# Kernel optimization log

Hardware: AMD Instinct MI355X
Metric: run time of the kernel (lower is better)

Reference implementation:

```python
import jax, jax.numpy as jnp
from jax import lax
import numpy as np

D_MODEL = 1024
BATCH = 8
SEQ = 2048
DEPTH = 4

HEAD_DIM = 64
D_MIX = D_MODEL
A_HEADS = 4
B_HEADS = 4
C_GROUPS = 4
D_GROUPS = 4
A_W = A_HEADS * HEAD_DIM
B_W = B_HEADS * HEAD_DIM
C_W = C_GROUPS * HEAD_DIM
D_W = D_GROUPS * HEAD_DIM
N_NSA_KV = 6
CMP_LEN = 32
CMP_STRIDE = 16
CMP_HIDDEN = 256
SEL_BLOCK = 64
SEL_TOPK = 16
SEL_Q_CHUNK = 64
WIN = 512
FORCE = 1e4
DILATED_PAIRS = ((128, 1), (512, 4), (2048, 16))
BAND_BLOCK = 128
POOL_SIZES = (2, 4, 8, 16)
SG_CHUNK = 128
RMS_EPS = 1e-6
LN_EPS = 1e-5
NEG = -1e30
SPLITS = (A_W, N_NSA_KV * HEAD_DIM, 3 * A_HEADS, A_W, 3 * B_W, B_W, C_W, C_W, 2 * D_W, D_W)
D_IN = A_W + N_NSA_KV * HEAD_DIM + 3 * A_HEADS + A_W + 3 * B_W + B_W + C_W + C_W + 2 * D_W + D_W


def rmsnorm(x, g):
    xf = x.astype(jnp.float32)
    y = xf * lax.rsqrt(jnp.mean(xf * xf, axis=-1, keepdims=True) + RMS_EPS)
    return (y * g.astype(jnp.float32)).astype(x.dtype)


def banded_attention(q, k, v, max_dist):
    Bn, H, L, Dh = q.shape
    Hk = k.shape[1]
    rep = H // Hk
    blk = BAND_BLOCK
    n_prev = -(-max_dist // blk)
    nb = -(-L // blk)
    Lp = nb * blk
    pad = Lp - L
    q = jnp.pad(q, ((0, 0), (0, 0), (0, pad), (0, 0)))
    k = jnp.pad(k, ((0, 0), (0, 0), (n_prev * blk, pad), (0, 0)))
    v = jnp.pad(v, ((0, 0), (0, 0), (n_prev * blk, pad), (0, 0)))
    qb = q.reshape(Bn, Hk, rep, nb, blk, Dh)
    kb = k.reshape(Bn, Hk, nb + n_prev, blk, Dh)
    vb = v.reshape(Bn, Hk, nb + n_prev, blk, Dh)
    kw = jnp.concatenate([kb[:, :, r:r + nb] for r in range(n_prev + 1)], axis=3)
    vw = jnp.concatenate([vb[:, :, r:r + nb] for r in range(n_prev + 1)], axis=3)
    s = jnp.einsum('bgrnqd,bgnkd->bgrnqk', qb, kw).astype(jnp.float32) * (Dh ** -0.5)
    qpos = jnp.arange(nb)[:, None, None] * blk + jnp.arange(blk)[None, :, None]
    kpos = jnp.arange(nb)[:, None, None] * blk + jnp.arange((n_prev + 1) * blk)[None, None, :] - n_prev * blk
    dist = qpos - kpos
    mask = (dist >= 0) & (dist <= max_dist) & (kpos >= 0)
    s = jnp.where(mask, s, NEG)
    lse = jax.nn.logsumexp(s, axis=-1)
    p = jnp.exp(s - lse[..., None])
    o = jnp.einsum('bgrnqk,bgnkd->bgrnqd', p.astype(vw.dtype), vw)
    o = o.reshape(Bn, H, Lp, Dh)[:, :, :L]
    lse = lse.reshape(Bn, H, Lp)[:, :, :L]
    return o, lse


def nsa_mixer(q, kv, gates, pe_cmp, w_cmp1, w_cmp2):
    Bn, S, H, Dh = q.shape
    scale = Dh ** -0.5
    t = jnp.arange(S)
    n_cmp = (S - CMP_LEN) // CMP_STRIDE + 1
    cidx = jnp.arange(n_cmp)[:, None] * CMP_STRIDE + jnp.arange(CMP_LEN)[None, :]
    kvc = kv[:, :, 0:2][:, cidx] + pe_cmp.transpose(1, 0, 2)
    flat = kvc.transpose(0, 1, 3, 2, 4).reshape(Bn, n_cmp, 2, CMP_LEN * Dh)
    hid = jax.nn.gelu(jnp.einsum('bnjf,jfh->bnjh', flat, w_cmp1))
    comp = jnp.einsum('bnjh,jhd->bnjd', hid, w_cmp2)
    k_c, v_c = comp[:, :, 0], comp[:, :, 1]
    s_c = jnp.einsum('bshd,bnd->bhsn', q, k_c).astype(jnp.float32) * scale
    valid_c = cidx[:, -1][None, :] <= t[:, None]
    p_c = jax.nn.softmax(jnp.where(valid_c, s_c, NEG), axis=-1) * valid_c
    o_cmp = jnp.einsum('bhsn,bnd->bshd', p_c.astype(v_c.dtype), v_c)
    n_slc = S // SEL_BLOCK
    cmp_start = jnp.arange(n_cmp) * CMP_STRIDE
    sel_start = jnp.arange(n_slc) * SEL_BLOCK
    overlap = ((cmp_start[:, None] < sel_start[None, :] + SEL_BLOCK)
               & (cmp_start[:, None] + CMP_LEN > sel_start[None, :])).astype(jnp.float32)
    imp = jnp.einsum('bhsn,nj->bsj', p_c, overlap)
    cur = t // SEL_BLOCK
    j = jnp.arange(n_slc)
    forced = (j[None, :] == 0) | (j[None, :] == cur[:, None]) | (j[None, :] == cur[:, None] - 1)
    valid_s = j[None, :] <= cur[:, None]
    imp = jnp.where(forced, FORCE, jnp.where(valid_s, imp, -FORCE))
    k_top = min(SEL_TOPK, n_slc)
    _, sel_idx = lax.top_k(imp, k_top)
    kb = kv[:, :, 2].reshape(Bn, n_slc, SEL_BLOCK, Dh)
    vb = kv[:, :, 3].reshape(Bn, n_slc, SEL_BLOCK, Dh)
    nq = S // SEL_Q_CHUNK
    qc = q.reshape(Bn, nq, SEL_Q_CHUNK, H, Dh).transpose(1, 0, 2, 3, 4)
    ic = sel_idx.reshape(Bn, nq, SEL_Q_CHUNK, k_top).transpose(1, 0, 2, 3)
    tc = t.reshape(nq, SEL_Q_CHUNK)

    def sel_chunk(args):
        qq, ii, tt = args
        kg = jax.vmap(lambda a, b: a[b])(kb, ii)
        vg = jax.vmap(lambda a, b: a[b])(vb, ii)
        kpos = ii[..., None] * SEL_BLOCK + jnp.arange(SEL_BLOCK)
        ok = kpos <= tt[None, :, None, None]
        s = jnp.einsum('bchd,bckld->bhckl', qq, kg).astype(jnp.float32) * scale
        s = jnp.where(ok[:, None], s, NEG).reshape(Bn, H, SEL_Q_CHUNK, k_top * SEL_BLOCK)
        p = jax.nn.softmax(s, axis=-1)
        return jnp.einsum('bhcn,bcnd->bchd', p.astype(vg.dtype),
                          vg.reshape(Bn, SEL_Q_CHUNK, k_top * SEL_BLOCK, Dh))

    o_slc = lax.map(sel_chunk, (qc, ic, tc))
    o_slc = o_slc.transpose(1, 0, 2, 3, 4).reshape(Bn, S, H, Dh)
    o_win, _ = banded_attention(q.transpose(0, 2, 1, 3), kv[:, :, 4][:, None], kv[:, :, 5][:, None], WIN - 1)
    o_win = o_win.transpose(0, 2, 1, 3)
    g = jax.nn.sigmoid(gates.astype(jnp.float32))[..., None]
    o = (g[:, :, 0] * o_cmp.astype(jnp.float32) + g[:, :, 1] * o_slc.astype(jnp.float32)
         + g[:, :, 2] * o_win.astype(jnp.float32))
    return o.reshape(Bn, S, H * Dh)


def dilated_mixer(q, k, v):
    Bn, H, S, Dh = q.shape
    outs, lses = [], []
    for window, dil in DILATED_PAIRS:
        L = S // dil

        def by_stride(a):
            return a.reshape(Bn, H, L, dil, Dh).transpose(0, 1, 3, 2, 4).reshape(Bn, H * dil, L, Dh)

        o, lse = banded_attention(by_stride(q), by_stride(k), by_stride(v), window // dil)
        outs.append(o.reshape(Bn, H, dil, L, Dh).transpose(0, 1, 3, 2, 4).reshape(Bn, H, S, Dh))
        lses.append(lse.reshape(Bn, H, dil, L).transpose(0, 1, 3, 2).reshape(Bn, H, S))
    w = jax.nn.softmax(jnp.stack(lses, axis=0), axis=0)
    o = jnp.sum(w[..., None] * jnp.stack(outs, axis=0).astype(jnp.float32), axis=0)
    return o.transpose(0, 2, 1, 3).reshape(Bn, S, H * Dh)


def pool_mixer(c, w_pool, pool_scale):
    Bn, S, _ = c.shape
    cf = c.astype(jnp.float32).reshape(Bn, S, C_GROUPS, HEAD_DIM)
    cs = jnp.pad(jnp.cumsum(cf, axis=1), ((0, 0), (1, 0), (0, 0), (0, 0)))
    t = jnp.arange(S)
    outs = []
    for g, w in enumerate(POOL_SIZES):
        lo = jnp.maximum(t + 1 - w, 0)
        win_sum = cs[:, 1:, g] - cs[:, lo, g]
        cnt = (t + 1 - lo).astype(jnp.float32)
        outs.append(win_sum / cnt[None, :, None] - cf[:, :, g])
    pooled = jnp.stack(outs, axis=2)
    mixed = jnp.einsum('bsgc,gcd->bsgd', pooled, w_pool.astype(jnp.float32))
    return mixed.reshape(Bn, S, C_W) * pool_scale.astype(jnp.float32)


def spatial_gating(uv, ln_g, ln_b, w_sp, b_sp):
    Bn, S, _ = uv.shape
    u, v = jnp.split(uv, 2, axis=-1)
    vf = v.astype(jnp.float32)
    mu = jnp.mean(vf, axis=-1, keepdims=True)
    var = jnp.mean(jnp.square(vf - mu), axis=-1, keepdims=True)
    vn = (vf - mu) * lax.rsqrt(var + LN_EPS) * ln_g.astype(jnp.float32) + ln_b.astype(jnp.float32)
    nc = S // SG_CHUNK
    vn = vn.reshape(Bn, nc, SG_CHUNK, D_GROUPS, HEAD_DIM)
    w = w_sp.astype(jnp.float32) * jnp.tril(jnp.ones((SG_CHUNK, SG_CHUNK), jnp.float32))
    z = jnp.einsum('gij,bnjgc->bnigc', w, vn) + b_sp.astype(jnp.float32).T[None, None, :, :, None]
    return u.astype(jnp.float32) * z.reshape(Bn, S, D_W)


def hybrid_layer(x, g_pre, w_in, pe_cmp, w_cmp1, w_cmp2, w_pool, pool_scale,
                 sg_ln_g, sg_ln_b, w_sp, b_sp, w_out, g_post):
    Bn, S, _ = x.shape
    h = rmsnorm(x, g_pre)
    proj = h @ w_in
    split_points = np.cumsum(np.array(SPLITS))[:-1].tolist()
    a_q, a_kv, a_g, a_z, b_qkv, b_z, c_in, c_z, d_uv, d_z = jnp.split(proj, split_points, axis=-1)
    y_a = nsa_mixer(a_q.reshape(Bn, S, A_HEADS, HEAD_DIM), a_kv.reshape(Bn, S, N_NSA_KV, HEAD_DIM),
                    a_g.reshape(Bn, S, 3, A_HEADS), pe_cmp, w_cmp1, w_cmp2)
    bqkv = b_qkv.reshape(Bn, S, 3, B_HEADS, HEAD_DIM).transpose(2, 0, 3, 1, 4)
    y_b = dilated_mixer(bqkv[0], bqkv[1], bqkv[2])
    y_c = pool_mixer(c_in, w_pool, pool_scale)
    y_d = spatial_gating(d_uv, sg_ln_g, sg_ln_b, w_sp, b_sp)
    y = jnp.concatenate([
        (y_a * jax.nn.silu(a_z.astype(jnp.float32))).astype(x.dtype),
        (y_b * jax.nn.silu(b_z.astype(jnp.float32))).astype(x.dtype),
        (y_c * jax.nn.silu(c_z.astype(jnp.float32))).astype(x.dtype),
        (y_d * jax.nn.silu(d_z.astype(jnp.float32))).astype(x.dtype),
    ], axis=-1)
    out = y @ w_out
    return x + rmsnorm(out, g_post)


def setup_inputs(seed: int = 0) -> dict:
    key = jax.random.key(seed)
    ks = jax.random.split(key, 16)
    f32 = jnp.float32
    n = lambda k, shape: jax.random.normal(k, shape, f32)
    return {
        "x": n(ks[0], (BATCH, SEQ, D_MODEL)),
        "g_pre": 1.0 + 0.1 * n(ks[1], (DEPTH, D_MODEL)),
        "w_in": n(ks[2], (DEPTH, D_MODEL, D_IN)) * D_MODEL ** -0.5,
        "pe_cmp": 0.2 * n(ks[3], (DEPTH, 2, CMP_LEN, HEAD_DIM)),
        "w_cmp1": n(ks[4], (DEPTH, 2, CMP_LEN * HEAD_DIM, CMP_HIDDEN)) * (CMP_LEN * HEAD_DIM) ** -0.5,
        "w_cmp2": n(ks[5], (DEPTH, 2, CMP_HIDDEN, HEAD_DIM)) * CMP_HIDDEN ** -0.5,
        "w_pool": n(ks[6], (DEPTH, C_GROUPS, HEAD_DIM, HEAD_DIM)) * HEAD_DIM ** -0.5,
        "pool_scale": 1.0 + 0.1 * n(ks[7], (DEPTH, C_W)),
        "sg_ln_g": 1.0 + 0.1 * n(ks[8], (DEPTH, D_W)),
        "sg_ln_b": 0.02 * n(ks[9], (DEPTH, D_W)),
        "w_sp": n(ks[10], (DEPTH, D_GROUPS, SG_CHUNK, SG_CHUNK)) * SG_CHUNK ** -0.5,
        "b_sp": 1.0 + 0.1 * n(ks[11], (DEPTH, D_GROUPS, SG_CHUNK)),
        "w_out": n(ks[12], (DEPTH, D_MIX, D_MODEL)) * D_MIX ** -0.5,
        "g_post": 1.0 + 0.1 * n(ks[13], (DEPTH, D_MODEL)),
    }


def reference(x, g_pre, w_in, pe_cmp, w_cmp1, w_cmp2, w_pool, pool_scale,
              sg_ln_g, sg_ln_b, w_sp, b_sp, w_out, g_post):
    for l in range(DEPTH):
        x = hybrid_layer(x, g_pre[l], w_in[l], pe_cmp[l], w_cmp1[l], w_cmp2[l], w_pool[l], pool_scale[l],
                         sg_ln_g[l], sg_ln_b[l], w_sp[l], b_sp[l], w_out[l], g_post[l])
    return x
```

## Files before the change

kernel.hip:

```cpp
#include <hip/hip_runtime.h>
#include <hip/hip_cooperative_groups.h>
#include <cstdio>
namespace cg = cooperative_groups;

typedef unsigned short u16;
using bf16x8 = __attribute__((ext_vector_type(8))) short;
using s16x4 = __attribute__((ext_vector_type(4))) short;
using f32x16 = __attribute__((ext_vector_type(16))) float;
using f32x4 = __attribute__((ext_vector_type(4))) float;
using u32x4 = __attribute__((ext_vector_type(4))) unsigned;
using u32x2 = __attribute__((ext_vector_type(2))) unsigned;
typedef short v4i16_t __attribute__((ext_vector_type(4)));
#define DI __device__ __forceinline__
#define MFMA(a, b, c) __builtin_amdgcn_mfma_f32_32x32x16_bf16((a), (b), (c), 0, 0, 0)

constexpr int T_ = 16384, S_ = 2048, NP = 3328;
constexpr float C2 = 0.125f * 1.4426950408889634f;
constexpr float NEGB = -1e30f;

constexpr int C_AQ = 0, C_KCMP = 256, C_KSLC = 384, C_VSLC = 448, C_KWIN = 512, C_VWIN = 576, C_AZ = 640;
constexpr int C_BQ = 896, C_BK = 1152, C_BV = 1408, C_BZ = 1664, C_CIN = 1920, C_CZ = 2176, C_DU = 2432, C_DV = 2688, C_DZ = 2944, C_AG = 3200;

constexpr size_t al(size_t x) { return (x + 255) & ~(size_t)255; }
constexpr size_t OFF_WIN = 0;
constexpr size_t OFF_WOUT = OFF_WIN + al((size_t)4 * NP * 1024 * 2);
constexpr size_t OFF_W1 = OFF_WOUT + al((size_t)4 * 1024 * 1024 * 2);
constexpr size_t OFF_W2 = OFF_W1 + al((size_t)4 * 2 * 256 * 2048 * 2);
constexpr size_t OFF_XB = OFF_W2 + al((size_t)4 * 2 * 64 * 256 * 2);
constexpr size_t OFF_RN = OFF_XB + al((size_t)T_ * 1024 * 2);
constexpr size_t OFF_PROJ = OFF_RN + al((size_t)T_ * 4);
constexpr size_t OFF_SSQ = OFF_PROJ + al((size_t)T_ * NP * 2);
constexpr size_t OFF_KC = OFF_SSQ + al((size_t)T_ * 16 * 4);
constexpr size_t OFF_VCT = OFF_KC + al((size_t)8 * 128 * 64 * 2);
constexpr size_t OFF_OWIN = OFF_VCT + al((size_t)8 * 128 * 64 * 2);
constexpr size_t OFF_ODIL = OFF_OWIN + al((size_t)T_ * 256 * 2);
constexpr size_t OFF_LSE = OFF_ODIL + al((size_t)3 * T_ * 256 * 2);
constexpr size_t OFF_WPT = OFF_LSE + al((size_t)3 * T_ * 4 * 4);
constexpr size_t OFF_WSP = OFF_WPT + al((size_t)16 * 64 * 64 * 2);
constexpr size_t OFF_OUTB = OFF_WSP + al((size_t)16 * 128 * 128 * 2);
constexpr size_t OFF_BAR = OFF_OUTB + al((size_t)T_ * 1024 * 2);
constexpr size_t WS_TOTAL = OFF_BAR + 16384;
static_assert(WS_TOTAL <= (size_t)256 * 1024 * 1024, "workspace layout exceeds the guaranteed 256 MiB");

struct Params {
  const float *x, *g_pre, *w_in, *pe_cmp, *w_cmp1, *w_cmp2, *w_pool, *pool_scale, *sg_ln_g, *sg_ln_b, *w_sp, *b_sp, *w_out, *g_post;
  float* out;
  char* ws;
};

DI char* opq(char* q) { size_t z = 0; asm volatile("" : "+s"(z)); return q + z; }
DI int tidx() { int t = threadIdx.x; asm volatile("" : "+v"(t)); return t; }
DI float bf2f(u16 v) { return __uint_as_float((unsigned)v << 16); }
DI unsigned pk2(float a, float b) {
  typedef __bf16 bf2 __attribute__((ext_vector_type(2)));
  typedef float f2 __attribute__((ext_vector_type(2)));
  f2 v = {a, b};
  bf2 r = __builtin_convertvector(v, bf2);
  return __builtin_bit_cast(unsigned, r);
}
DI u16 f2bf(float x) { return (u16)(pk2(x, 0.f) & 0xffffu); }
DI float lo16(unsigned w) { return __uint_as_float(w << 16); }
DI float hi16(unsigned w) { return __uint_as_float(w & 0xffff0000u); }
DI int crow(int r, int hi) { return (r & 3) + 8 * (r >> 2) + 4 * hi; }
DI float ex2(float x) { return __builtin_amdgcn_exp2f(x); }
DI float sigmoidf_(float x) { return 1.f / (1.f + __expf(-x)); }
DI float siluf_(float x) { return x / (1.f + __expf(-x)); }
DI float wave_sum(float v) {
#pragma unroll
  for (int o = 32; o >= 1; o >>= 1) v += __shfl_xor(v, o, 64);
  return v;
}
DI bf16x8 pack8(const f32x16& x, int s8) {
  u32x4 p;
  p[0] = pk2(x[8 * s8 + 0], x[8 * s8 + 1]); p[1] = pk2(x[8 * s8 + 2], x[8 * s8 + 3]);
  p[2] = pk2(x[8 * s8 + 4], x[8 * s8 + 5]); p[3] = pk2(x[8 * s8 + 6], x[8 * s8 + 7]);
  return __builtin_bit_cast(bf16x8, p);
}
DI s16x4 trread(const char* p) {
  return __builtin_bit_cast(s16x4, __builtin_amdgcn_ds_read_tr16_b64_v4i16((__attribute__((address_space(3))) v4i16_t*)p));
}


#define XB_TMO      128
#define XB_XCNT(j)  (256  + 64 * (j))
#define XB_XSUB(j)  (1280 + 64 * (j))
#define XB_XGEN(j)  (2304 + 64 * (j))
#define XB_TOP      3328
#define XB_TOPGEN   3392
#define XCD_BAR_WORDS 3456
#define XB_SPIN_CAP (1u << 22)
#define LAS __attribute__((address_space(3)))
DI unsigned xb_ld(unsigned* p)              { return __hip_atomic_load(p, __ATOMIC_RELAXED, __HIP_MEMORY_SCOPE_AGENT); }
DI unsigned xb_add(unsigned* p, unsigned v) { return __hip_atomic_fetch_add(p, v, __ATOMIC_RELAXED, __HIP_MEMORY_SCOPE_AGENT); }
DI unsigned xb_xcc_id() { return (unsigned)__builtin_amdgcn_s_getreg((3 << 11) | 20) & 0xFu; }
#define XB_SPIN(cond, bar) do { unsigned _sp = 0; while (cond) { __builtin_amdgcn_s_sleep(1); \
    if ((++_sp & 255u) == 0u) { if (xb_ld(&(bar)[XB_TMO])) break; if (_sp > XB_SPIN_CAP) { atomicAdd(&(bar)[XB_TMO], 1u); break; } } } } while (0)
struct XcdBarrier { unsigned* bar; unsigned x; volatile LAS unsigned* st; };
DI XcdBarrier xcd_barrier_post(unsigned* bar, volatile LAS unsigned* st) {
    XcdBarrier b; b.bar = bar; b.x = xb_xcc_id(); b.st = st;
    if (threadIdx.x == 0) (void)xb_add(&bar[XB_XCNT(b.x)], 1u);
    return b;
}
DI void xcd_barrier_complete(unsigned* bar, unsigned x, unsigned& nloc, unsigned& nx) {
    const unsigned G = gridDim.x * gridDim.y * gridDim.z;
    unsigned sum, cnt, mine, sp = 0u;
    for (;;) {
        sum = 0u; cnt = 0u; mine = 0u;
#pragma unroll
        for (unsigned j = 0; j < 16; ++j) { const unsigned c = xb_ld(&bar[XB_XCNT(j)]); sum += c; cnt += (c > 0u) ? 1u : 0u; mine = (j == x) ? c : mine; }
        if (sum == G) break;
        __builtin_amdgcn_s_sleep(1);
        if ((++sp & 255u) == 0u) { if (xb_ld(&bar[XB_TMO])) break; if (sp > XB_SPIN_CAP) { atomicAdd(&bar[XB_TMO], 1u); break; } }
    }
    nloc = mine > 0u ? mine : 1u; nx = cnt > 0u ? cnt : 1u;
}
DI void xcd_barrier(const XcdBarrier& b) {
    asm volatile("s_waitcnt vmcnt(0)" ::: "memory");
    __syncthreads();
    if (threadIdx.x == 0) {
        unsigned* bar = b.bar;
        __builtin_amdgcn_s_waitcnt(0);
        unsigned nloc = b.st[0], nx = b.st[1];
        if (nloc == 0u) { xcd_barrier_complete(bar, b.x, nloc, nx); b.st[0] = nloc; b.st[1] = nx; }
        const unsigned old = xb_add(&bar[XB_XSUB(b.x)], 1u);
        const unsigned gen = old / nloc;
        if (old + 1u == (gen + 1u) * nloc) {
            __builtin_amdgcn_fence(__ATOMIC_RELEASE, "agent");
            asm volatile("s_waitcnt vmcnt(0)" ::: "memory");
            const unsigned og = xb_add(&bar[XB_TOP], 1u);
            const unsigned tg = og / nx;
            if (og + 1u == (tg + 1u) * nx) xb_add(&bar[XB_TOPGEN], 1u);
            else XB_SPIN(xb_ld(&bar[XB_TOPGEN]) == tg, bar);
            __builtin_amdgcn_fence(__ATOMIC_ACQUIRE, "agent");
            xb_add(&bar[XB_XGEN(b.x)], 1u);
            asm volatile("s_waitcnt vmcnt(0)" ::: "memory");
        } else {
            XB_SPIN(xb_ld(&bar[XB_XGEN(b.x)]) == gen, bar);
            __builtin_amdgcn_fence(__ATOMIC_ACQUIRE, "agent");
            asm volatile("s_waitcnt vmcnt(0)" ::: "memory");
        }
    }
    __syncthreads();
}

template <int WGN, int INS, int IMS, bool DB, class LdW, class LdX>
DI void gemm_core(f32x16 (&acc)[INS][IMS], const int KT, LdW ldw, LdX ldx, char* lds, const int tid) {
  constexpr int WGM = 4 / WGN;
  constexpr int WROWS = WGN * 32 * INS, XROWS = WGM * 32 * IMS, NROWS = WROWS + XROWS, NCH = NROWS / 32, NCHW = WROWS / 32, BUFB = NROWS * 144;
  const int lane = tid & 63, wid = tid >> 6, l31 = lane & 31, hi = lane >> 5;
  const int wn = (WGN == 2) ? (wid >> 1) : wid, wm = (WGN == 2) ? (wid & 1) : 0;
  const int offa = (wn * 32 * INS + l31) * 144 + hi * 16;
  const int offb = (WROWS + wm * 32 * IMS + l31) * 144 + hi * 16;
#pragma unroll
  for (int a = 0; a < INS; ++a)
#pragma unroll
    for (int b = 0; b < IMS; ++b)
#pragma unroll
      for (int r = 0; r < 16; ++r) acc[a][b][r] = 0.f;
#define GLOAD(dst, kt_) _Pragma("unroll") for (int i = 0; i < NCH; ++i) { dst[i] = (i < NCHW) ? ldw(i, tid >> 3, (kt_) * 64 + (tid & 7) * 8) : ldx(i - NCHW, tid >> 3, (kt_) * 64 + (tid & 7) * 8); }
#define LSTORE(src, base) _Pragma("unroll") for (int i = 0; i < NCH; ++i) { const int c = tid + 256 * i; *(u32x4*)((base) + (c >> 3) * 144 + (c & 7) * 16) = src[i]; }
#define COMPUTE_PIPE(buf) { const char* pa = (buf) + offa; const char* pb = (buf) + offb; \
    bf16x8 fa[2][INS], fb[2][IMS]; \
    _Pragma("unroll") for (int in = 0; in < INS; ++in) fa[0][in] = *(const bf16x8*)(pa + in * 32 * 144); \
    _Pragma("unroll") for (int im = 0; im < IMS; ++im) fb[0][im] = *(const bf16x8*)(pb + im * 32 * 144); \
    _Pragma("unroll") for (int s = 0; s < 4; ++s) { \
      if (s < 3) { _Pragma("unroll") for (int in = 0; in < INS; ++in) fa[(s + 1) & 1][in] = *(const bf16x8*)(pa + in * 32 * 144 + (s + 1) * 32); \
        _Pragma("unroll") for (int im = 0; im < IMS; ++im) fb[(s + 1) & 1][im] = *(const bf16x8*)(pb + im * 32 * 144 + (s + 1) * 32); } \
      _Pragma("unroll") for (int im = 0; im < IMS; ++im) _Pragma("unroll") for (int in = 0; in < INS; ++in) \
        acc[in][im] = MFMA(fa[s & 1][in], fb[s & 1][im], acc[in][im]); } }
#define COMPUTE_FLAT(buf) { const char* pa = (buf) + offa; const char* pb = (buf) + offb; \
    _Pragma("unroll") for (int s = 0; s < 4; ++s) { \
      bf16x8 fa[INS], fb[IMS]; \
      _Pragma("unroll") for (int in = 0; in < INS; ++in) fa[in] = *(const bf16x8*)(pa + in * 32 * 144 + s * 32); \
      _Pragma("unroll") for (int im = 0; im < IMS; ++im) fb[im] = *(const bf16x8*)(pb + im * 32 * 144 + s * 32); \
      _Pragma("unroll") for (int im = 0; im < IMS; ++im) _Pragma("unroll") for (int in = 0; in < INS; ++in) \
        acc[in][im] = MFMA(fa[in], fb[im], acc[in][im]); } }
  if (DB) {
    u32x4 preA[NCH], preB[NCH];
    GLOAD(preA, 0)
    GLOAD(preB, 1)
    __syncthreads();
    LSTORE(preA, lds)
    __syncthreads();
    for (int kt = 0; kt < KT; kt += 2) {
      if (kt + 2 < KT) { GLOAD(preA, kt + 2) }
      COMPUTE_PIPE(lds)
      LSTORE(preB, lds + BUFB)
      __syncthreads();
      if (kt + 3 < KT) { GLOAD(preB, kt + 3) }
      COMPUTE_PIPE(lds + BUFB)
      if (kt + 2 < KT) { LSTORE(preA, lds) }
      __syncthreads();
    }
  } else {
    u32x4 pre[NCH];
    GLOAD(pre, 0)
    for (int kt = 0; kt < KT; ++kt) {
      __syncthreads();
      LSTORE(pre, lds)
      __syncthreads();
      if (kt + 1 < KT) { GLOAD(pre, kt + 1) }
      if (INS >= 4) COMPUTE_FLAT(lds) else COMPUTE_PIPE(lds)
    }
  }
#undef GLOAD
#undef LSTORE
// ... 188 lines not shown
}

DI void outproj_item(const Params& p, int l, int it, char* lds) {
  char* const ws_ = opq(p.ws);
  const int mt = (it & 7) * 16 + ((it >> 3) & 15), nt = it >> 7;
  const u16* W = (const u16*)(ws_ + OFF_WOUT) + ((size_t)l * 1024 + nt * 256) * 1024;
  const u16* Y = (const u16*)(ws_ + OFF_XB) + (size_t)mt * 128 * 1024;
  f32x16 acc[4][2];
  const int tid = tidx();
  gemm_core<2, 4, 2, false>(acc, 16, [&](int i, int r0, int k) -> u32x4 { return *(const u32x4*)((W + i * 32768) + (unsigned)(r0 * 1024 + k)); },
               [&](int i, int r0, int k) -> u32x4 { return *(const u32x4*)((Y + i * 32768) + (unsigned)(r0 * 1024 + k)); }, lds, tid);
  const int lane = tid & 63, wid = tid >> 6, l31 = lane & 31, hi = lane >> 5, wn = wid >> 1, wm = wid & 1;
  u16* outb = (u16*)(ws_ + OFF_OUTB);
  float* ssq = (float*)(ws_ + OFF_SSQ);
  constexpr int RS = 256 * 2 + 16;
  __syncthreads();
#pragma unroll
  for (int im = 0; im < 2; ++im) {
    const int tl = wm * 64 + im * 32 + l31;
    float ss = 0.f;
#pragma unroll
    for (int in = 0; in < 4; ++in)
#pragma unroll
      for (int g = 0; g < 4; ++g) {
        const int n = wn * 128 + in * 32 + 8 * g + 4 * hi;
        const float o0 = acc[in][im][4 * g], o1 = acc[in][im][4 * g + 1], o2 = acc[in][im][4 * g + 2], o3 = acc[in][im][4 * g + 3];
        ss += o0 * o0 + o1 * o1 + o2 * o2 + o3 * o3;
        u32x2 v; v[0] = pk2(o0, o1); v[1] = pk2(o2, o3);
        *(u32x2*)(lds + tl * RS + n * 2) = v;
      }
    ss += __shfl_xor(ss, 32, 64);
    if (hi == 0) ssq[((size_t)mt * 128 + tl) * 16 + nt * 2 + wn] = ss;
  }
  __syncthreads();
#pragma unroll 4
  for (int i = 0; i < 16; ++i) {
    const int c = tid + 256 * i, tl = c >> 5, ch = c & 31;
    const u32x4 v = *(const u32x4*)(lds + tl * RS + ch * 16);
    *(u32x4*)(outb + ((size_t)mt * 128 + tl) * 1024 + nt * 256 + ch * 8) = v;
  }
}

template <int NR>
DI void resid_rows(const Params& p, int l, int row0, const float* xin) {
  char* const ws_ = opq(p.ws);
  const int lane = tidx() & 63;
  const u16* outb = (const u16*)(ws_ + OFF_OUTB);
  const float* ssq = (const float*)(ws_ + OFF_SSQ);
  u32x2 ob[NR][4]; f32x4 xv[NR][4]; f32x4 sq[NR][2];
#pragma unroll
  for (int r = 0; r < NR; ++r) {
    const size_t row = (size_t)(row0 + r);
    sq[r][0] = *(const f32x4*)(ssq + row * 16); sq[r][1] = *(const f32x4*)(ssq + row * 16 + 4);
#pragma unroll
    for (int i = 0; i < 4; ++i) { const int idx = i * 256 + lane * 4; ob[r][i] = *(const u32x2*)(outb + row * 1024 + idx); xv[r][i] = *(const f32x4*)(xin + row * 1024 + idx); }
  }
  f32x4 gq[4];
#pragma unroll
  for (int i = 0; i < 4; ++i) gq[i] = *(const f32x4*)(p.g_post + l * 1024 + i * 256 + lane * 4);
  u16* xb = (u16*)(ws_ + OFF_XB);
#pragma unroll
  for (int r = 0; r < NR; ++r) {
    const size_t row = (size_t)(row0 + r);
    const float ss = ((sq[r][0][0] + sq[r][0][1]) + (sq[r][0][2] + sq[r][0][3])) + ((sq[r][1][0] + sq[r][1][1]) + (sq[r][1][2] + sq[r][1][3]));
    const float r2 = rsqrtf(ss * (1.f / 1024.f) + 1e-6f);
    float s2 = 0.f;
#pragma unroll
    for (int i = 0; i < 4; ++i) {
      const int idx = i * 256 + lane * 4;
      const f32x4 o = {lo16(ob[r][i][0]), hi16(ob[r][i][0]), lo16(ob[r][i][1]), hi16(ob[r][i][1])};
      f32x4 xn;
#pragma unroll
      for (int e = 0; e < 4; ++e) { xn[e] = xv[r][i][e] + o[e] * r2 * gq[i][e]; s2 += xn[e] * xn[e]; }
      *(f32x4*)(p.out + row * 1024 + idx) = xn;
      if (l < 3) { u32x2 o2; o2[0] = pk2(xn[0], xn[1]); o2[1] = pk2(xn[2], xn[3]); *(u32x2*)(xb + row * 1024 + idx) = o2; }
    }
    s2 = wave_sum(s2);
    if (lane == 0) ((float*)(ws_ + OFF_RN))[row] = rsqrtf(s2 * (1.f / 1024.f) + 1e-6f);
  }
}

DI void cmp_item(const Params& p, int l, int it, char* lds) {
  char* const ws_ = opq(p.ws);
  const int j = it >> 5, mt = it & 31;
  const u16* proj = (const u16*)(ws_ + OFF_PROJ);
  const u16* W1 = (const u16*)(ws_ + OFF_W1) + (size_t)(l * 2 + j) * 256 * 2048;
  const u16* W2 = (const u16*)(ws_ + OFF_W2) + (size_t)(l * 2 + j) * 64 * 256;
  const float* pe = p.pe_cmp + (size_t)(l * 2 + j) * 32 * 64;
  const int kvcol = C_KCMP + 64 * j;
  f32x16 acc[2][1];
  const int tid = tidx();
  gemm_core<4, 2, 1, false>(acc, 32, [&](int i, int r0, int k) -> u32x4 { return *(const u32x4*)((W1 + i * 65536) + (unsigned)(r0 * 2048 + k)); },
   [&](int i, int row, int k) -> u32x4 {
    const int rr = mt * 32 + row, b = rr >> 7; int n = rr & 127; if (n > 126) n = 126;
    const int l32 = k >> 6, d = k & 63;
    const u32x4 raw = *(const u32x4*)(proj + ((size_t)b * S_ + 16 * n + l32) * NP + kvcol + d);
    const f32x4 e0 = *(const f32x4*)(pe + l32 * 64 + d), e1 = *(const f32x4*)(pe + l32 * 64 + d + 4);
    u32x4 o;
    o[0] = pk2(lo16(raw[0]) + e0[0], hi16(raw[0]) + e0[1]); o[1] = pk2(lo16(raw[1]) + e0[2], hi16(raw[1]) + e0[3]);
    o[2] = pk2(lo16(raw[2]) + e1[0], hi16(raw[2]) + e1[1]); o[3] = pk2(lo16(raw[3]) + e1[2], hi16(raw[3]) + e1[3]);
    return o; }, lds, tid);
  const int lane = tid & 63, wid = tid >> 6, l31 = lane & 31, hi = lane >> 5;
#pragma unroll
  for (int a = 0; a < 2; ++a)
#pragma unroll
    for (int r = 0; r < 16; ++r) {
      const float x = acc[a][0][r]; const float u = 0.7978845608028654f * (x + 0.044715f * x * x * x);
      acc[a][0][r] = x / (1.f + __expf(-2.f * u));
    }
  f32x16 c2[2];
#pragma unroll
  for (int r = 0; r < 16; ++r) { c2[0][r] = 0.f; c2[1][r] = 0.f; }
#pragma unroll
  for (int in = 0; in < 2; ++in)
#pragma unroll
    for (int s2 = 0; s2 < 2; ++s2) {
      const bf16x8 h0 = pack8(acc[in][0], s2);
#pragma unroll
      for (int dt = 0; dt < 2; ++dt) {
        const u16* wp = W2 + (size_t)(dt * 32 + l31) * 256 + wid * 64 + in * 32 + 16 * s2 + 4 * hi;
        const s16x4 lo = *(const s16x4*)wp, hh = *(const s16x4*)(wp + 8);
        const bf16x8 wf = {lo[0], lo[1], lo[2], lo[3], hh[0], hh[1], hh[2], hh[3]};
        c2[dt] = MFMA(wf, h0, c2[dt]);
      }
    }
  float* red = (float*)lds;
  __syncthreads();
  for (int w = 0; w < 4; ++w) {
    if (wid == w) {
#pragma unroll
      for (int dt = 0; dt < 2; ++dt)
#pragma unroll
        for (int r = 0; r < 16; ++r) {
          float* q = red + (dt * 32 + crow(r, hi)) * 32 + l31;
          if (w == 0) *q = c2[dt][r]; else *q += c2[dt][r];
        }
    }
    __syncthreads();
  }
  u16* kc = (u16*)(ws_ + OFF_KC); u16* vct = (u16*)(ws_ + OFF_VCT);
#pragma unroll 4
  for (int i = 0; i < 8; ++i) {
    const int e = tid + 256 * i;
    if (j == 0) { const int tok = e >> 6, d = e & 63; const int rr = mt * 32 + tok; kc[(size_t)rr * 64 + d] = f2bf(red[d * 32 + tok]); }
    else { const int d = e >> 5, tok = e & 31; const int rr = mt * 32 + tok, b = rr >> 7, n = rr & 127; vct[((size_t)b * 64 + d) * 128 + n] = f2bf(red[d * 32 + tok]); }
  }
  __syncthreads();
}

DI void win_item(const Params& p, int it, char* lds) {
  char* const ws_ = opq(p.ws);
  const int b = it & 7, qt = it >> 3, q0 = qt * 32;
  const int tid = tidx(), lane = tid & 63, h = tid >> 6, l31 = lane & 31, hi = lane >> 5;
  const u16* proj = (const u16*)(ws_ + OFF_PROJ);
  const int t = q0 + l31; const size_t tok = (size_t)b * S_ + t;
  bf16x8 qr[4];
#pragma unroll
  for (int s = 0; s < 4; ++s) qr[s] = *(const bf16x8*)(proj + tok * NP + C_AQ + h * 64 + 16 * s + 8 * hi);
  char* ldsK = lds; char* ldsV = lds + 9216;
  f32x16 o[2];
#pragma unroll
  for (int r = 0; r < 16; ++r) { o[0][r] = 0.f; o[1][r] = 0.f; }
  float m = M_INIT, lsum = 0.f;
  const int klo = (q0 - 511 > 0 ? q0 - 511 : 0) >> 6, khi = (q0 + 31) >> 6;
  __syncthreads();
  attn_stream(tid, proj, C_KWIN, C_VWIN, khi - klo + 1,
              [&](int ti, int row) { return b * S_ + (klo + ti) * 64 + row; },
// ... 324 lines not shown
    for (int i = 0; i < 8; ++i) vv[i] = *(const f32x4*)(vals + q * 32 + i * 4);
    unsigned bits = 0u;
#pragma unroll
    for (int jj = 0; jj < 4; ++jj) {
      const int j = sub * 4 + jj; const float v = vals[q * 32 + j];
      int cnt = 0;
#pragma unroll
      for (int j2 = 0; j2 < 32; ++j2) { const float w = vv[j2 >> 2][j2 & 3]; cnt += ((w > v) || (w == v && j2 < j)) ? 1 : 0; }
      if (cnt < 16 && j <= cur) bits |= 1u << j;
    }
    if (bits) atomicOr(&selm[q], bits);
  }
  __syncthreads();
  const unsigned mymask = selm[l31];
  unsigned anym = mymask, allm = mymask;
#pragma unroll
  for (int o = 16; o >= 1; o >>= 1) { anym |= (unsigned)__shfl_xor((int)anym, o, 64); allm &= (unsigned)__shfl_xor((int)allm, o, 64); }
  anym = __builtin_amdgcn_readfirstlane(anym);
  allm = __builtin_amdgcn_readfirstlane(allm);
  if (tid < 32) { if ((anym >> tid) & 1u) jlist[__builtin_popcount(anym & ((1u << tid) - 1u))] = tid; }
  f32x16 o[2];
#pragma unroll
  for (int r = 0; r < 16; ++r) { o[0][r] = 0.f; o[1][r] = 0.f; }
  float m = M_INIT, lsum = 0.f;
#pragma unroll
  for (int r = 0; r < 16; ++r) { yst[r * 256 + tid] = ya[0][r]; yst[(16 + r) * 256 + tid] = ya[1][r]; }
  __syncthreads();
  attn_stream(tid, proj, C_KSLC, C_VSLC, __builtin_popcount(anym),
              [&](int ti, int row) { return b * S_ + jlist[ti] * 64 + row; },
              [&](int ti) { const int jb = jlist[ti]; return (jb < cur) && ((allm >> jb) & 1u); },
              [&](int ti, int kr) { const int jb = jlist[ti]; return ((mymask >> jb) & 1u) && (jb * 64 + kr <= t); },
              qr, o, m, lsum, lds);
#pragma unroll
  for (int r = 0; r < 16; ++r) { ya[0][r] = yst[r * 256 + tid]; ya[1][r] = yst[(16 + r) * 256 + tid]; }
  lsum += __shfl_xor(lsum, 32, 64);
  const float il = g1 / lsum;
  const u16* ow = (const u16*)(ws_ + OFF_OWIN);
  u16* y = (u16*)(ws_ + OFF_XB);
#pragma unroll
  for (int db = 0; db < 2; ++db)
#pragma unroll
    for (int g = 0; g < 4; ++g) {
      const int col = h * 64 + 32 * db + 8 * g + 4 * hi;
      const u32x2 w = *(const u32x2*)(ow + tok * 256 + col), az = *(const u32x2*)(proj + tok * NP + C_AZ + col);
      const float v0 = (ya[db][4 * g] + o[db][4 * g] * il + g2 * lo16(w[0])) * siluf_(lo16(az[0]));
      const float v1 = (ya[db][4 * g + 1] + o[db][4 * g + 1] * il + g2 * hi16(w[0])) * siluf_(hi16(az[0]));
      const float v2 = (ya[db][4 * g + 2] + o[db][4 * g + 2] * il + g2 * lo16(w[1])) * siluf_(lo16(az[1]));
      const float v3 = (ya[db][4 * g + 3] + o[db][4 * g + 3] * il + g2 * hi16(w[1])) * siluf_(hi16(az[1]));
      u32x2 v; v[0] = pk2(v0, v1); v[1] = pk2(v2, v3);
      *(u32x2*)(y + tok * 1024 + col) = v;
    }
}

DI void dilcomb_item(const Params& p, int it) {
  char* const ws_ = opq(p.ws);
  const u16* proj = (const u16*)(ws_ + OFF_PROJ);
  const u16* od = (const u16*)(ws_ + OFF_ODIL);
  const float* lse = (const float*)(ws_ + OFF_LSE);
  u16* y = (u16*)(ws_ + OFF_XB);
#pragma unroll
  for (int i = 0; i < 4; ++i) {
    const int idx = it * 1024 + i * 256 + threadIdx.x;
    const size_t tok = idx >> 5; const int c8 = idx & 31, h = c8 >> 3;
    const float l0 = lse[((size_t)0 * T_ + tok) * 4 + h], l1 = lse[((size_t)1 * T_ + tok) * 4 + h], l2 = lse[((size_t)2 * T_ + tok) * 4 + h];
    const float mx = fmaxf(l0, fmaxf(l1, l2));
    float w0 = __expf(l0 - mx), w1 = __expf(l1 - mx), w2 = __expf(l2 - mx);
    const float iw = 1.f / (w0 + w1 + w2); w0 *= iw; w1 *= iw; w2 *= iw;
    const u32x4 a = *(const u32x4*)(od + ((size_t)0 * T_ + tok) * 256 + c8 * 8), bq = *(const u32x4*)(od + ((size_t)1 * T_ + tok) * 256 + c8 * 8), cq = *(const u32x4*)(od + ((size_t)2 * T_ + tok) * 256 + c8 * 8);
    const u32x4 z = *(const u32x4*)(proj + tok * NP + C_BZ + c8 * 8);
    u32x4 r;
#pragma unroll
    for (int e = 0; e < 4; ++e) {
      const float v0 = (w0 * lo16(a[e]) + w1 * lo16(bq[e]) + w2 * lo16(cq[e])) * siluf_(lo16(z[e]));
      const float v1 = (w0 * hi16(a[e]) + w1 * hi16(bq[e]) + w2 * hi16(cq[e])) * siluf_(hi16(z[e]));
      r[e] = pk2(v0, v1);
    }
    *(u32x4*)(y + tok * 1024 + 256 + c8 * 8) = r;
  }
}

__global__ void __launch_bounds__(256, 2) hybrid_megakernel(Params p) {
  __shared__ __attribute__((aligned(16))) char lds[73728];
  __shared__ uint4 xb_words;
  cg::grid_group grid = cg::this_grid();
  char* const ws_ = p.ws;
  if (p.ws == nullptr) grid.sync();
  if (threadIdx.x == 0) xb_words = make_uint4(0u, 0u, 0u, 0u);
  __syncthreads();
  const XcdBarrier xb = xcd_barrier_post((unsigned*)(ws_ + OFF_BAR), (volatile LAS unsigned*)&xb_words);
  const int nb = gridDim.x, bid = blockIdx.x;
  const int wid = threadIdx.x >> 6;
  for (int it = bid; it < 3328 + 1024 + 1024 + 32 + 16 + 64; it += nb) {
    if (it < 3328) { const int l = it / 832, r = it % 832, ntile = r >> 4, ktile = r & 15;
      tr_tile(p.w_in + (size_t)l * 1024 * 3212, 3212, (u16*)(ws_ + OFF_WIN) + (size_t)l * NP * 1024, 1024, ktile * 64, ntile * 64, p.g_pre + l * 1024, 1, lds); }
    else if (it < 4352) { const int i2 = it - 3328, l = i2 >> 8, r = i2 & 255, ntile = r >> 4, ktile = r & 15;
      tr_tile(p.w_out + (size_t)l * 1024 * 1024, 1024, (u16*)(ws_ + OFF_WOUT) + (size_t)l * 1024 * 1024, 1024, ktile * 64, ntile * 64, nullptr, 0, lds); }
    else if (it < 5376) { const int i2 = it - 4352, mtx = i2 >> 7, r = i2 & 127, ntile = r >> 5, ktile = r & 31;
      tr_tile(p.w_cmp1 + (size_t)mtx * 2048 * 256, 256, (u16*)(ws_ + OFF_W1) + (size_t)mtx * 256 * 2048, 2048, ktile * 64, ntile * 64, nullptr, 0, lds); }
    else if (it < 5408) { const int i2 = it - 5376, mtx = i2 >> 2, ktile = i2 & 3;
      tr_tile(p.w_cmp2 + (size_t)mtx * 256 * 64, 64, (u16*)(ws_ + OFF_W2) + (size_t)mtx * 64 * 256, 256, ktile * 64, 0, nullptr, 0, lds); }
    else if (it < 5424) { const int mtx = it - 5408;
      tr_tile(p.w_pool + (size_t)mtx * 4096, 64, (u16*)(ws_ + OFF_WPT) + (size_t)mtx * 4096, 64, 0, 0, nullptr, 0, lds); }
    else { const int i2 = it - 5424, mtx = i2 >> 2, qd = i2 & 3;
      const float* src = p.w_sp + (size_t)mtx * 16384 + qd * 4096; u16* dst = (u16*)(ws_ + OFF_WSP) + (size_t)mtx * 16384 + qd * 4096;
      f32x4 v[4];
#pragma unroll
      for (int k = 0; k < 4; ++k) v[k] = *(const f32x4*)(src + (threadIdx.x + 256 * k) * 4);
#pragma unroll
      for (int k = 0; k < 4; ++k) {
        const int e = qd * 4096 + (threadIdx.x + 256 * k) * 4, i = e >> 7, j = e & 127;
        u32x2 o; o[0] = pk2(j <= i ? v[k][0] : 0.f, j + 1 <= i ? v[k][1] : 0.f); o[1] = pk2(j + 2 <= i ? v[k][2] : 0.f, j + 3 <= i ? v[k][3] : 0.f);
        *(u32x2*)(dst + (threadIdx.x + 256 * k) * 4) = o;
      } }
  }
  for (int it = bid; it < T_ / 32; it += nb) {
    const int row = it * 32 + wid * 8;
    rows_convert<8>(p.x + (size_t)row * 1024, (u16*)(ws_ + OFF_XB) + (size_t)row * 1024, (float*)(ws_ + OFF_RN) + row);
  }
  xcd_barrier(xb);
  for (int l = 0; l < 4; ++l) {
    for (int it = bid; it < 1536 + 256; it += nb) {
      if (it < 1536) { const int q = it >> 3; inproj_tile<4>(p, l, (it & 7) * 16 + (q & 15), q >> 4, lds); }
      else { const int i2 = it - 1536, q = i2 >> 3; inproj_tile<2>(p, l, (i2 & 7) * 16 + (q & 15), 24 + (q >> 4), lds); }
    }
    xcd_barrier(xb);
    for (int vb = bid; vb < 512; vb += nb) {
      if (vb < 64) cmp_item(p, l, vb, lds);
      else {
        const int j = vb - 64;
        win_item(p, j, lds);
        if (j + 448 < 512) win_item(p, j + 448, lds);
        for (int it = j; it < 1536; it += 448) dil_item(p, it, lds);
      }
    }
    xcd_barrier(xb);
    for (int vb = bid; vb < 512; vb += nb) {
      nsa_item(p, vb, lds);
      const int gi = vb >> 4;
      int start = 0, mine = 0;
      for (int g2 = 0; g2 <= gi; ++g2) {
        const int n = 32 - g2;
        const int d = (n <= 10) ? 2 : (n <= 22) ? 1 : 0;
        if (g2 < gi) start += 16 * d; else mine = d;
      }
      start += (vb & 15) * mine;
      for (int k = 0; k < mine; ++k) { sgu_item(p, l, start + k, lds); pool_item(p, l, start + k, lds); dilcomb_item(p, start + k); }
    }
    xcd_barrier(xb);
    for (int it = bid; it < 512; it += nb) outproj_item(p, l, it, lds);
    xcd_barrier(xb);
    const float* xin = (l == 0) ? p.x : p.out;
    for (int it = bid; it < T_ / 16; it += nb) resid_rows<4>(p, l, it * 16 + wid * 4, xin);
    if (l < 3) xcd_barrier(xb);
  }
}

extern "C" void kernel_launch(void* const* d_in, const int* in_sizes, int n_in, void* d_out, int out_size, void* d_ws, size_t ws_size, hipStream_t stream) {
  static int grid_blocks = 0;
  if (!grid_blocks) {
    int dev = 0, cus = 0, per_cu = 0;
    hipGetDevice(&dev);
    hipDeviceGetAttribute(&cus, hipDeviceAttributeMultiprocessorCount, dev);
    hipOccupancyMaxActiveBlocksPerMultiprocessor(&per_cu, hybrid_megakernel, 256, 0);
    if (per_cu > 2) per_cu = 2;
    if (per_cu < 1) per_cu = 1;
    grid_blocks = cus * per_cu;
  }
  if (ws_size < WS_TOTAL) { fprintf(stderr, "workspace too small: %zu < %zu\n", ws_size, (size_t)WS_TOTAL); return; }
  Params p{};
  p.x = (const float*)d_in[0]; p.g_pre = (const float*)d_in[1]; p.w_in = (const float*)d_in[2]; p.pe_cmp = (const float*)d_in[3];
  p.w_cmp1 = (const float*)d_in[4]; p.w_cmp2 = (const float*)d_in[5]; p.w_pool = (const float*)d_in[6]; p.pool_scale = (const float*)d_in[7];
  p.sg_ln_g = (const float*)d_in[8]; p.sg_ln_b = (const float*)d_in[9]; p.w_sp = (const float*)d_in[10]; p.b_sp = (const float*)d_in[11];
  p.w_out = (const float*)d_in[12]; p.g_post = (const float*)d_in[13];
  p.out = (float*)d_out; p.ws = (char*)d_ws;
  hipMemsetAsync((char*)d_ws + OFF_BAR, 0, 16384, stream);
  void* args[] = {&p};
  hipError_t e = hipLaunchCooperativeKernel((void*)hybrid_megakernel, dim3(grid_blocks), dim3(256), args, 0, stream);
  if (e != hipSuccess) fprintf(stderr, "cooperative launch failed: %s (grid %d)\n", hipGetErrorString(e), grid_blocks);
}
```

Before: 1.573 ms.

## Replace grid-wide barriers with eight per-batch group barriers inside each layer

Adds eight independent barrier groups, chosen by blockIdx & 7. It remaps the compression, pooling/gating/combine and residual work items so that each group of blocks handles only one batch element's rows. Most intra-layer grid barriers then synchronise only the blocks of one group instead of the whole grid, which cuts barrier cost and straggler waiting. This relies on the work item mapping being entirely batch-local, and on the in-projection reading only rows the same group wrote in the residual step. A wrong mapping would be a silent race.

Result: no change. 1.550 ms (-1.5%).

```diff
diff --git a/kernel.hip b/kernel.hip
--- a/kernel.hip
+++ b/kernel.hip
@@ -39,7 +39,7 @@
 constexpr size_t OFF_WSP = OFF_WPT + al((size_t)16 * 64 * 64 * 2);
 constexpr size_t OFF_OUTB = OFF_WSP + al((size_t)16 * 128 * 128 * 2);
 constexpr size_t OFF_BAR = OFF_OUTB + al((size_t)T_ * 1024 * 2);
-constexpr size_t WS_TOTAL = OFF_BAR + 16384;
+constexpr size_t WS_TOTAL = OFF_BAR + 9 * 16384;
 static_assert(WS_TOTAL <= (size_t)256 * 1024 * 1024, "workspace layout exceeds the guaranteed 256 MiB");
 
 struct Params {
@@ -95,14 +95,13 @@
 DI unsigned xb_xcc_id() { return (unsigned)__builtin_amdgcn_s_getreg((3 << 11) | 20) & 0xFu; }
 #define XB_SPIN(cond, bar) do { unsigned _sp = 0; while (cond) { __builtin_amdgcn_s_sleep(1); \
     if ((++_sp & 255u) == 0u) { if (xb_ld(&(bar)[XB_TMO])) break; if (_sp > XB_SPIN_CAP) { atomicAdd(&(bar)[XB_TMO], 1u); break; } } } } while (0)
-struct XcdBarrier { unsigned* bar; unsigned x; volatile LAS unsigned* st; };
-DI XcdBarrier xcd_barrier_post(unsigned* bar, volatile LAS unsigned* st) {
-    XcdBarrier b; b.bar = bar; b.x = xb_xcc_id(); b.st = st;
+struct XcdBarrier { unsigned* bar; unsigned x; volatile LAS unsigned* st; unsigned G; };
+DI XcdBarrier xcd_barrier_post(unsigned* bar, volatile LAS unsigned* st, unsigned G) {
+    XcdBarrier b; b.bar = bar; b.x = xb_xcc_id(); b.st = st; b.G = G;
     if (threadIdx.x == 0) (void)xb_add(&bar[XB_XCNT(b.x)], 1u);
     return b;
 }
-DI void xcd_barrier_complete(unsigned* bar, unsigned x, unsigned& nloc, unsigned& nx) {
-    const unsigned G = gridDim.x * gridDim.y * gridDim.z;
+DI void xcd_barrier_complete(unsigned* bar, unsigned x, unsigned G, unsigned& nloc, unsigned& nx) {
     unsigned sum, cnt, mine, sp = 0u;
     for (;;) {
         sum = 0u; cnt = 0u; mine = 0u;
@@ -121,7 +120,7 @@
         unsigned* bar = b.bar;
         __builtin_amdgcn_s_waitcnt(0);
         unsigned nloc = b.st[0], nx = b.st[1];
-        if (nloc == 0u) { xcd_barrier_complete(bar, b.x, nloc, nx); b.st[0] = nloc; b.st[1] = nx; }
+        if (nloc == 0u) { xcd_barrier_complete(bar, b.x, b.G, nloc, nx); b.st[0] = nloc; b.st[1] = nx; }
         const unsigned old = xb_add(&bar[XB_XSUB(b.x)], 1u);
         const unsigned gen = old / nloc;
         if (old + 1u == (gen + 1u) * nloc) {
@@ -476,7 +475,7 @@
 
 DI void cmp_item(const Params& p, int l, int it, char* lds) {
   char* const ws_ = opq(p.ws);
-  const int j = it >> 5, mt = it & 31;
+  const int j = it >> 5, mt = (it & 7) * 4 + ((it >> 3) & 3);
   const u16* proj = (const u16*)(ws_ + OFF_PROJ);
   const u16* W1 = (const u16*)(ws_ + OFF_W1) + (size_t)(l * 2 + j) * 256 * 2048;
   const u16* W2 = (const u16*)(ws_ + OFF_W2) + (size_t)(l * 2 + j) * 64 * 256;
@@ -967,12 +966,15 @@
 __global__ void __launch_bounds__(256, 2) hybrid_megakernel(Params p) {
   __shared__ __attribute__((aligned(16))) char lds[73728];
   __shared__ uint4 xb_words;
+  __shared__ uint4 xg_words;
   cg::grid_group grid = cg::this_grid();
   char* const ws_ = p.ws;
   if (p.ws == nullptr) grid.sync();
-  if (threadIdx.x == 0) xb_words = make_uint4(0u, 0u, 0u, 0u);
-  __syncthreads();
-  const XcdBarrier xb = xcd_barrier_post((unsigned*)(ws_ + OFF_BAR), (volatile LAS unsigned*)&xb_words);
+  if (threadIdx.x == 0) { xb_words = make_uint4(0u, 0u, 0u, 0u); xg_words = make_uint4(0u, 0u, 0u, 0u); }
+  __syncthreads();
+  const XcdBarrier xb = xcd_barrier_post((unsigned*)(ws_ + OFF_BAR), (volatile LAS unsigned*)&xb_words, gridDim.x);
+  const bool grp = (gridDim.x % 8u) == 0u;
+  const XcdBarrier xg = grp ? xcd_barrier_post((unsigned*)(ws_ + OFF_BAR) + (1 + (blockIdx.x & 7)) * 4096, (volatile LAS unsigned*)&xg_words, gridDim.x / 8u) : xb;
   const int nb = gridDim.x, bid = blockIdx.x;
   const int wid = threadIdx.x >> 6;
   for (int it = bid; it < 3328 + 1024 + 1024 + 32 + 16 + 64; it += nb) {
@@ -1008,7 +1010,7 @@
       if (it < 1536) { const int q = it >> 3; inproj_tile<4>(p, l, (it & 7) * 16 + (q & 15), q >> 4, lds); }
       else { const int i2 = it - 1536, q = i2 >> 3; inproj_tile<2>(p, l, (i2 & 7) * 16 + (q & 15), 24 + (q >> 4), lds); }
     }
-    xcd_barrier(xb);
+    xcd_barrier(xg);
     for (int vb = bid; vb < 512; vb += nb) {
       if (vb < 64) cmp_item(p, l, vb, lds);
       else {
@@ -1018,7 +1020,7 @@
         for (int it = j; it < 1536; it += 448) dil_item(p, it, lds);
       }
     }
-    xcd_barrier(xb);
+    xcd_barrier(xg);
     for (int vb = bid; vb < 512; vb += nb) {
       nsa_item(p, vb, lds);
       const int gi = vb >> 4;
@@ -1026,17 +1028,19 @@
       for (int g2 = 0; g2 <= gi; ++g2) {
         const int n = 32 - g2;
         const int d = (n <= 10) ? 2 : (n <= 22) ? 1 : 0;
-        if (g2 < gi) start += 16 * d; else mine = d;
+        if (g2 < gi) start += 2 * d; else mine = d;
       }
-      start += (vb & 15) * mine;
-      for (int k = 0; k < mine; ++k) { sgu_item(p, l, start + k, lds); pool_item(p, l, start + k, lds); dilcomb_item(p, start + k); }
-    }
-    xcd_barrier(xb);
+      start += ((vb >> 3) & 1) * mine;
+      const int x = vb & 7;
+      for (int k = 0; k < mine; ++k) { const int slot = start + k; sgu_item(p, l, slot * 8 + x, lds); pool_item(p, l, slot * 8 + x, lds); dilcomb_item(p, x * 64 + slot); }
+    }
+    xcd_barrier(xg);
     for (int it = bid; it < 512; it += nb) outproj_item(p, l, it, lds);
-    xcd_barrier(xb);
+    xcd_barrier(xg);
     const float* xin = (l == 0) ? p.x : p.out;
-    for (int it = bid; it < T_ / 16; it += nb) resid_rows<4>(p, l, it * 16 + wid * 4, xin);
-    if (l < 3) xcd_barrier(xb);
+    for (int vb = bid; vb < 512; vb += nb)
+      for (int j = vb >> 3; j < 128; j += 64) resid_rows<4>(p, l, (vb & 7) * 2048 + j * 16 + wid * 4, xin);
+    if (l < 3) xcd_barrier(xg);
   }
 }
 
@@ -1058,7 +1062,7 @@
   p.sg_ln_g = (const float*)d_in[8]; p.sg_ln_b = (const float*)d_in[9]; p.w_sp = (const float*)d_in[10]; p.b_sp = (const float*)d_in[11];
   p.w_out = (const float*)d_in[12]; p.g_post = (const float*)d_in[13];
   p.out = (float*)d_out; p.ws = (char*)d_ws;
-  hipMemsetAsync((char*)d_ws + OFF_BAR, 0, 16384, stream);
+  hipMemsetAsync((char*)d_ws + OFF_BAR, 0, 9 * 16384, stream);
   void* args[] = {&p};
   hipError_t e = hipLaunchCooperativeKernel((void*)hybrid_megakernel, dim3(grid_blocks), dim3(256), args, 0, stream);
   if (e != hipSuccess) fprintf(stderr, "cooperative launch failed: %s (grid %d)\n", hipGetErrorString(e), grid_blocks);
```
